# Kernel tuning notes

Measured on AMD Instinct MI355X. Metric: run time of the kernel, lower is better.

Reference implementation:

```python
import math
import jax, jax.numpy as jnp
from jax import lax

D_MODEL = 2048
BATCH = 4
SEQ = 8192
DEPTH = 1
DEC_BATCH = 8
DEC_SEQ = 64
PAST_LEN = 2048

CHUNK = 64
NORM_EPS = 1e-6
MLA_HEADS = 16
Q_LORA = 512
KV_LORA = 512
QK_NOPE = 128
QK_ROPE = 64
V_HEAD = 128
ROPE_THETA = 10000.0
Q_BLOCK = 128
SSD_INNER = 2 * D_MODEL
SSD_HEADDIM = 64
SSD_HEADS = SSD_INNER // SSD_HEADDIM
SSD_GROUPS = 8
SSD_STATE = 128
SSD_CONV = 4
SSD_CHUNK = CHUNK
CONV_DIM = SSD_INNER + 2 * SSD_GROUPS * SSD_STATE
D_FF = 5632
FFN_CONV = 3
OFF_Q = 0
OFF_KV = OFF_Q + Q_LORA
OFF_Z = OFF_KV + KV_LORA + QK_ROPE
OFF_XBC = OFF_Z + SSD_INNER
OFF_DT = OFF_XBC + CONV_DIM
OFF_GATE = OFF_DT + SSD_HEADS
IN_DIM = OFF_GATE + 2 * D_MODEL


def rmsnorm(x, g):
    xf = x.astype(jnp.float32)
    xf = xf * lax.rsqrt(jnp.mean(xf * xf, axis=-1, keepdims=True) + NORM_EPS)
    return (xf * g.astype(jnp.float32)).astype(x.dtype)


def rope(x, pos):
    half = x.shape[-1] // 2
    inv = ROPE_THETA ** (-jnp.arange(half, dtype=jnp.float32) / half)
    ang = pos.astype(jnp.float32)[:, None] * inv[None, :]
    shape = (1, pos.shape[0]) + (1,) * (x.ndim - 3) + (half,)
    cos = jnp.cos(ang).reshape(shape)
    sin = jnp.sin(ang).reshape(shape)
    xf = x.astype(jnp.float32)
    x1, x2 = xf[..., :half], xf[..., half:]
    return jnp.concatenate([x1 * cos - x2 * sin, x1 * sin + x2 * cos], axis=-1).astype(x.dtype)


def causal_dwconv(x, hist, w, b):
    K = w.shape[0]
    L = x.shape[1]
    xp = jnp.concatenate([hist.astype(x.dtype), x], axis=1)
    y = b + xp[:, 0:L] * w[0]
    for k in range(1, K):
        y = y + xp[:, k:k + L] * w[k]
    return y, xp[:, -(K - 1):]


def mla_queries(cq, q_norm_g, w_uq, pos):
    q = jnp.einsum('blr,rhd->blhd', rmsnorm(cq, q_norm_g), w_uq)
    return q[..., :QK_NOPE], rope(q[..., QK_NOPE:], pos)


def mla_latents(kv, kv_norm_g, pos):
    return rmsnorm(kv[..., :KV_LORA], kv_norm_g), rope(kv[..., KV_LORA:], pos)


def mla_expand(ckv, w_ukv):
    kvh = jnp.einsum('bsr,rhd->bshd', ckv, w_ukv)
    return kvh[..., :QK_NOPE], kvh[..., QK_NOPE:]


def mla_attend(qn, qp, kn, kp, v, mask):
    scale = (QK_NOPE + QK_ROPE) ** -0.5
    s = (jnp.einsum('bqhd,bkhd->bhqk', qn, kn, preferred_element_type=jnp.float32)
         + jnp.einsum('bqhr,bkr->bhqk', qp, kp, preferred_element_type=jnp.float32)) * scale
    if mask is not None:
        s = jnp.where(mask, s, -jnp.inf)
    p = jax.nn.softmax(s, axis=-1).astype(v.dtype)
    return jnp.einsum('bhqk,bkhd->bqhd', p, v)


def mla_prompt_attention(qn, qp, kn, kp, v):
    b, S = qn.shape[:2]
    nb = S // Q_BLOCK
    qn_b = jnp.moveaxis(qn.reshape(b, nb, Q_BLOCK, MLA_HEADS, QK_NOPE), 1, 0)
    qp_b = jnp.moveaxis(qp.reshape(b, nb, Q_BLOCK, MLA_HEADS, QK_ROPE), 1, 0)
    kchunk = jnp.arange(S) // CHUNK

    def blk(args):
        i, qn_i, qp_i = args
        qchunk = (i * Q_BLOCK + jnp.arange(Q_BLOCK)) // CHUNK
        mask = kchunk[None, :] <= qchunk[:, None]
        return mla_attend(qn_i, qp_i, kn, kp, v, mask)

    out = lax.map(blk, (jnp.arange(nb), qn_b, qp_b))
    return jnp.moveaxis(out, 0, 1).reshape(b, S, MLA_HEADS, V_HEAD)


def ssd_scan(x, dt, A, Bm, Cm, h0):
    f32 = jnp.float32
    b, L = x.shape[:2]
    Q = SSD_CHUNK if L % SSD_CHUNK == 0 else L
    nc = L // Q
    Hg = SSD_HEADS // SSD_GROUPS
    xdt = (x.astype(f32) * dt[..., None]).reshape(b, nc, Q, SSD_GROUPS, Hg, SSD_HEADDIM)
    a = (dt * A).reshape(b, nc, Q, SSD_GROUPS, Hg)
    Bc = Bm.astype(f32).reshape(b, nc, Q, SSD_GROUPS, SSD_STATE)
    Cc = Cm.astype(f32).reshape(b, nc, Q, SSD_GROUPS, SSD_STATE)
    xs = (jnp.moveaxis(xdt, 1, 0), jnp.moveaxis(a, 1, 0), jnp.moveaxis(Bc, 1, 0), jnp.moveaxis(Cc, 1, 0))
    causal = jnp.tril(jnp.ones((Q, Q), dtype=bool))[None, :, :, None, None]

    def step(h, inp):
        xc, ac, bc, cc = inp
        acum = jnp.cumsum(ac, axis=1)
        seg = acum[:, :, None] - acum[:, None, :]
        Lm = jnp.exp(jnp.where(causal, seg, -jnp.inf))
        cb = jnp.einsum('bign,bjgn->bijg', cc, bc)
        y = jnp.einsum('bijg,bijgh,bjghp->bighp', cb, Lm, xc)
        y = y + jnp.einsum('bign,bghpn->bighp', cc, h) * jnp.exp(acum)[..., None]
        decay = jnp.exp(acum[:, -1:] - acum)
        h = h * jnp.exp(acum[:, -1])[..., None, None] + jnp.einsum('bjgn,bjgh,bjghp->bghpn', bc, decay, xc)
        return h, y

    h_init = h0.astype(f32).reshape(b, SSD_GROUPS, Hg, SSD_HEADDIM, SSD_STATE)
    h, ys = lax.scan(step, h_init, xs)
    y = jnp.moveaxis(ys, 0, 1).reshape(b, L, SSD_HEADS, SSD_HEADDIM)
    return y, h.reshape(b, SSD_HEADS, SSD_HEADDIM, SSD_STATE)


def encoder_layer(x, pos, ckv_past, kpe_past, sconv_hist, ssd_h0, fconv_hist, p):
    b, L, _ = x.shape
    f32 = jnp.float32
    u = rmsnorm(x, p['pre_mix_g'])
    proj = jnp.einsum('bld,de->ble', u, p['w_in'])

    qn, qp = mla_queries(proj[..., OFF_Q:OFF_KV], p['q_norm_g'], p['w_uq'], pos)
    ckv, kpe = mla_latents(proj[..., OFF_KV:OFF_Z], p['kv_norm_g'], pos)
    if ckv_past is None:
        kn, v = mla_expand(ckv, p['w_ukv'])
        att = mla_prompt_attention(qn, qp, kn, kpe, v)
    else:
        ckv_all = jnp.concatenate([ckv_past.astype(ckv.dtype), ckv], axis=1)
        kpe_all = jnp.concatenate([kpe_past.astype(kpe.dtype), kpe], axis=1)
        kn, v = mla_expand(ckv_all, p['w_ukv'])
        att = mla_attend(qn, qp, kn, kpe_all, v, None)
    o_mla = att.reshape(b, L, MLA_HEADS * V_HEAD) @ p['w_o_mla']

    z = proj[..., OFF_Z:OFF_XBC]
    xbc, sconv_tail = causal_dwconv(proj[..., OFF_XBC:OFF_DT], sconv_hist, p['ssd_conv_w'], p['ssd_conv_b'])
    xbc = jax.nn.silu(xbc)
    xs = xbc[..., :SSD_INNER].reshape(b, L, SSD_HEADS, SSD_HEADDIM)
    Bm = xbc[..., SSD_INNER:SSD_INNER + SSD_GROUPS * SSD_STATE].reshape(b, L, SSD_GROUPS, SSD_STATE)
    Cm = xbc[..., SSD_INNER + SSD_GROUPS * SSD_STATE:].reshape(b, L, SSD_GROUPS, SSD_STATE)
    dt = jax.nn.softplus(proj[..., OFF_DT:OFF_GATE].astype(f32) + p['ssd_dt_bias'].astype(f32))
    A = -jnp.exp(p['ssd_A_log'].astype(f32))
    y, h_new = ssd_scan(xs, dt, A, Bm, Cm, ssd_h0)
    y = y + xs.astype(f32) * p['ssd_D'].astype(f32)[:, None]
    y = y.reshape(b, L, SSD_INNER) * jax.nn.silu(z.astype(f32))
    yg = y.reshape(b, L, SSD_GROUPS, SSD_INNER // SSD_GROUPS)
    yg = yg * lax.rsqrt(jnp.mean(yg * yg, axis=-1, keepdims=True) + NORM_EPS)
    y = (yg.reshape(b, L, SSD_INNER) * p['ssd_norm_g'].astype(f32)).astype(x.dtype)
    o_ssd = y @ p['w_o_ssd']

    g_a = jax.nn.sigmoid(proj[..., OFF_GATE:OFF_GATE + D_MODEL])
    g_b = jax.nn.sigmoid(proj[..., OFF_GATE + D_MODEL:])
    mix = (g_a * o_mla + g_b * o_ssd) @ p['w_out']
    x = x + rmsnorm(mix, p['post_mix_g'])

    up = rmsnorm(x, p['pre_ffn_g']) @ p['w_up']
    upc, fconv_tail = causal_dwconv(up, fconv_hist, p['ffn_conv_w'], p['ffn_conv_b'])
    hdn = jax.nn.silu(upc[..., :D_FF]) * upc[..., D_FF:]
    x = x + rmsnorm(hdn @ p['w_down'], p['post_ffn_g'])
    return x, ckv, kpe, sconv_tail, h_new.astype(x.dtype), fconv_tail


def setup_inputs(seed: int = 0) -> dict:
    key = jax.random.key(seed)
    ks = iter(jax.random.split(key, 40))
    f32 = jnp.float32

    def nrm(shape, scale=1.0):
        return jax.random.normal(next(ks), shape, f32) * scale

    def gain(n):
        return 1.0 + 0.02 * nrm((DEPTH, n))

    dt0 = jnp.exp(jax.random.uniform(next(ks), (DEPTH, SSD_HEADS), f32, math.log(1e-3), math.log(1e-1)))
    dt_bias = dt0 + jnp.log(-jnp.expm1(-dt0))
    a_log = jnp.log(jax.random.uniform(next(ks), (DEPTH, SSD_HEADS), f32, 1.0, 16.0))
    return {
        'x_prompt': nrm((BATCH, SEQ, D_MODEL)),
        'x_sample': nrm((DEC_BATCH, DEC_SEQ, D_MODEL)),
        'cache_mla_ckv': nrm((DEPTH, DEC_BATCH, PAST_LEN, KV_LORA)),
        'cache_mla_kpe': nrm((DEPTH, DEC_BATCH, PAST_LEN, QK_ROPE)),
        'state_ssd_conv': nrm((DEPTH, DEC_BATCH, SSD_CONV - 1, CONV_DIM)),
        'state_ssd': nrm((DEPTH, DEC_BATCH, SSD_HEADS, SSD_HEADDIM, SSD_STATE), 0.1),
        'state_ffn_conv': nrm((DEPTH, DEC_BATCH, FFN_CONV - 1, 2 * D_FF)),
        'pre_mix_g': gain(D_MODEL),
        'w_in': nrm((DEPTH, D_MODEL, IN_DIM), D_MODEL ** -0.5),
        'q_norm_g': gain(Q_LORA),
        'w_uq': nrm((DEPTH, Q_LORA, MLA_HEADS, QK_NOPE + QK_ROPE), Q_LORA ** -0.5),
        'kv_norm_g': gain(KV_LORA),
        'w_ukv': nrm((DEPTH, KV_LORA, MLA_HEADS, QK_NOPE + V_HEAD), KV_LORA ** -0.5),
        'ssd_conv_w': nrm((DEPTH, SSD_CONV, CONV_DIM), SSD_CONV ** -0.5),
        'ssd_conv_b': nrm((DEPTH, CONV_DIM), 0.02),
        'ssd_dt_bias': dt_bias,
        'ssd_A_log': a_log,
        'ssd_D': 1.0 + 0.1 * nrm((DEPTH, SSD_HEADS)),
        'ssd_norm_g': gain(SSD_INNER),
        'w_o_mla': nrm((DEPTH, MLA_HEADS * V_HEAD, D_MODEL), (MLA_HEADS * V_HEAD) ** -0.5),
        'w_o_ssd': nrm((DEPTH, SSD_INNER, D_MODEL), SSD_INNER ** -0.5),
        'w_out': nrm((DEPTH, D_MODEL, D_MODEL), D_MODEL ** -0.5),
        'post_mix_g': gain(D_MODEL),
        'pre_ffn_g': gain(D_MODEL),
        'w_up': nrm((DEPTH, D_MODEL, 2 * D_FF), D_MODEL ** -0.5),
        'ffn_conv_w': nrm((DEPTH, FFN_CONV, 2 * D_FF), FFN_CONV ** -0.5),
        'ffn_conv_b': nrm((DEPTH, 2 * D_FF), 0.02),
        'w_down': nrm((DEPTH, D_FF, D_MODEL), D_FF ** -0.5),
        'post_ffn_g': gain(D_MODEL),
    }


def reference(x_prompt, x_sample, cache_mla_ckv, cache_mla_kpe, state_ssd_conv, state_ssd, state_ffn_conv,
              pre_mix_g, w_in, q_norm_g, w_uq, kv_norm_g, w_ukv, ssd_conv_w, ssd_conv_b, ssd_dt_bias,
              ssd_A_log, ssd_D, ssd_norm_g, w_o_mla, w_o_ssd, w_out, post_mix_g, pre_ffn_g, w_up,
              ffn_conv_w, ffn_conv_b, w_down, post_ffn_g):
    bp, S, _ = x_prompt.shape
# ... rest of the reference not shown
```

## Files before the change

### kernel.hip

```cpp
#include <hip/hip_runtime.h>
#include <hip/hip_cooperative_groups.h>
#include <cstdio>
#include <cstdint>
namespace cg = cooperative_groups;

constexpr int DM = 2048, SEQP = 8192, NBP = 4, NBS = 8, LSAMP = 64, PAST = 2048;
constexpr int MP = NBP * SEQP;
constexpr int MS = NBS * LSAMP;
constexpr int MT = MP + MS;
constexpr int KVS = PAST + LSAMP;
constexpr int KVR = MP + NBS * KVS;
constexpr int QLORA = 512, KVLORA = 512, ROPE = 64, NOPE = 128, VHD = 128, NH = 16;
constexpr int SSD_IN = 4096, SSD_H = 64, SSD_P = 64, SSD_G = 8, SSD_N = 128, CONVD = 6144;
constexpr int DFF = 5632;
constexpr int OFF_Q = 0, OFF_KV = 512, OFF_Z = 1088, OFF_XBC = 5184, OFF_DT = 11328, OFF_GATE = 11392, IN_DIM = 15488;
constexpr int S1N = 1280;
constexpr int S2N = 10240;
constexpr int S3N = 4096;
constexpr int WIN_ROWS = S1N + S2N + S3N;
constexpr float EPS = 1e-6f;
constexpr float QSCALE = 0.07216878364870322f * 1.4426950408889634f;

constexpr size_t O_Y = 0;
constexpr size_t O_CKV_P = (size_t)MT * DM;
// ... 96 lines not shown
};

__device__ __forceinline__ unsigned cvt_pk_bf16(float lo, float hi) { return pk2(lo, hi); }
__device__ __forceinline__ u32x4 pack8(f32x4 v0, f32x4 v1) { u32x4 w; w.x = cvt_pk_bf16(v0[0], v0[1]); w.y = cvt_pk_bf16(v0[2], v0[3]); w.z = cvt_pk_bf16(v1[0], v1[1]); w.w = cvt_pk_bf16(v1[2], v1[3]); return w; }

struct EpiF32 {
    static constexpr bool PERM = false, AFTER_DRAIN = false;
    float* O; int ldc;
    __device__ __forceinline__ void operator()(const f32x4 (&acc)[2][2][4][2], const Unit& u, int wr, int wc, int fr, int fq) const {
        const int row0 = u.pm * BM + wr * 64 + fr, col0 = u.pn * BM + wc * 32 + 4 * fq;
#pragma unroll
        for (int ai = 0; ai < 2; ++ai)
#pragma unroll
            for (int m = 0; m < 4; ++m) { float* rowp = O + (size_t)(row0 + ai * HALF + m * 16) * ldc + col0;
#pragma unroll
                for (int bj = 0; bj < 2; ++bj)
#pragma unroll
                    for (int n = 0; n < 2; ++n) *(f32x4*)(rowp + bj * HALF + n * 16) = acc[ai][bj][m][n]; }
    }
};

template <int ACT, int HALO> struct EpiBf16S {
    static constexpr bool PERM = true, AFTER_DRAIN = false;
    bf16_t* O0; int ld0; int pn_split; bf16_t* O1; int ld1; bf16_t* halo; int ldh; float scale; int nt = 0;
    __device__ __forceinline__ void operator()(const f32x4 (&acc)[2][2][4][2], const Unit& u, int wr, int wc, int fr, int fq) const {
        const int row0 = u.pm * BM + wr * 64 + fr;
        bf16_t* base; int ld, colt;
        if (u.pn < pn_split) { base = O0; ld = ld0; colt = u.pn * BM; } else { base = O1; ld = ld1; colt = (u.pn - pn_split) * BM; }
        const int col0 = colt + wc * 32 + 8 * fq, gcol0 = u.pn * BM + wc * 32 + 8 * fq;
#pragma unroll
        for (int ai = 0; ai < 2; ++ai)
#pragma unroll
            for (int m = 0; m < 4; ++m) { const int row = row0 + ai * HALF + m * 16; bf16_t* rowp = base + (size_t)row * ld + col0;
#pragma unroll
                for (int bj = 0; bj < 2; ++bj) { f32x4 v0 = acc[ai][bj][m][0], v1 = acc[ai][bj][m][1];
                    if (ACT == 1) {
#pragma unroll
                        for (int e = 0; e < 4; ++e) { v0[e] = sigmoidf_(v0[e]); v1[e] = sigmoidf_(v1[e]); } }
                    v0 = v0 * scale; v1 = v1 * scale;
                    const u32x4 w = pack8(v0, v1);
                    if (nt) __builtin_nontemporal_store(w, (u32x4*)(rowp + bj * HALF)); else *(u32x4*)(rowp + bj * HALF) = w;
                    if (HALO > 0) { if (m == 3 && fr >= 16 - HALO) *(u32x4*)(halo + ((size_t)(row >> 6) * HALO + (fr - (16 - HALO))) * ldh + gcol0 + bj * HALF) = w; }
                } }
    }
};

struct EpiQ {
    static constexpr bool PERM = true, AFTER_DRAIN = false;
    bf16_t* QN; bf16_t* QPp; const float* tab;
    __device__ __forceinline__ void operator()(const f32x4 (&acc)[2][2][4][2], const Unit& u, int wr, int wc, int fr, int fq) const {
        const int row0 = u.pm * BM + wr * 64 + fr;
        if (u.pn < 8) {
            const int col0 = u.pn * BM + wc * 32 + 8 * fq;
#pragma unroll
            for (int ai = 0; ai < 2; ++ai)
#pragma unroll
                for (int m = 0; m < 4; ++m) { bf16_t* rowp = QN + (size_t)(row0 + ai * HALF + m * 16) * 2048 + col0;
#pragma unroll
                    for (int bj = 0; bj < 2; ++bj) *(u32x4*)(rowp + bj * HALF) = pack8(acc[ai][bj][m][0] * QSCALE, acc[ai][bj][m][1] * QSCALE); }
        } else {
            const int t = u.pn - 8, s = 4 * (wc & 1) + fq;
#pragma unroll
            for (int ai = 0; ai < 2; ++ai)
#pragma unroll
// ... 289 lines not shown
    const int c = lane & 7;
#pragma unroll
    for (int j = 0; j < 4; ++j) { const int n = (lane >> 3) + 8 * j; const LAS float* s = scr + (8 * c) * 33 + n;
        u32x4 o; o.x = pk2(s[0 * 33], s[1 * 33]); o.y = pk2(s[2 * 33], s[3 * 33]); o.z = pk2(s[4 * 33], s[5 * 33]); o.w = pk2(s[6 * 33], s[7 * 33]);
        *(u32x4*)(WT + (size_t)dst_row(mat, n0 + n) * K + k0 + 8 * c) = o; }
    asm volatile("s_waitcnt lgkmcnt(0)" ::: "memory");
}
__device__ __forceinline__ void rms_row_bf16(const float* xrow, const float* g, bf16* orow, int lane) {
    const f32x4* xr = (const f32x4*)xrow + lane; const f32x4* gr = (const f32x4*)g + lane;
    f32x4 v[8]; float s = 0.f;
#pragma unroll
    for (int j = 0; j < 8; ++j) { v[j] = __builtin_nontemporal_load(xr + 64 * j); s += (v[j].x * v[j].x + v[j].y * v[j].y) + (v[j].z * v[j].z + v[j].w * v[j].w); }
    const float rstd = 1.0f / sqrtf(wave_sum(s) * (1.f / DM) + EPS);
    u32x2* o8 = (u32x2*)orow + lane;
#pragma unroll
    for (int j = 0; j < 8; ++j) { const f32x4 gg = gr[64 * j]; u32x2 w; w.x = pk2(v[j].x * rstd * gg.x, v[j].y * rstd * gg.y); w.y = pk2(v[j].z * rstd * gg.z, v[j].w * rstd * gg.w); o8[64 * j] = w; }
}
__device__ __forceinline__ const float* x_row(const Frame& F, int r) { return r < MP ? F.in[0] + (size_t)r * DM : F.in[1] + (size_t)(r - MP) * DM; }

__device__ __forceinline__ void p0_prologue(Frame& F) {
    LAS float* scr = (LAS float*)(F.lds + F.wave * 16384);
    const int gw = blockIdx.x * NWAVES + F.wave, NGW = F.G * NWAVES;
    constexpr int I0 = 32 * (IN_DIM / 32), I1 = 8 * 96, I2 = 8 * 128, I3 = 32 * 64, I4 = 64 * 64, I5 = 32 * 64, I6 = 32 * 352, I7 = 88 * 64;
    constexpr int NITEMS = I0 + I1 + I2 + I3 + I4 + I5 + I6 + I7;
    unsigned char* ws = F.ws;
    for (int it = gw; it < NITEMS; it += NGW) {
        int r = it;
        if (r < I0) { p0_transpose_item(F.in[8], 2048, IN_DIM, (bf16*)(ws + WS_WIN), 0, nullptr, scr, r, F.lane); continue; } r -= I0;
        if (r < I1) { p0_transpose_item(F.in[10], 512, 3072, (bf16*)(ws + WS_WUQ), 1, nullptr, scr, r, F.lane); continue; } r -= I1;
        if (r < I2) { p0_transpose_item(F.in[12], 512, 4096, (bf16*)(ws + WS_WUKV), 2, nullptr, scr, r, F.lane); continue; } r -= I2;
        if (r < I3) { p0_transpose_item(F.in[19], 2048, 2048, (bf16*)(ws + WS_WOMLA), 3, nullptr, scr, r, F.lane); continue; } r -= I3;
        if (r < I4) { p0_transpose_item(F.in[20], 4096, 2048, (bf16*)(ws + WS_WOSSD), 3, F.in[18], scr, r, F.lane); continue; } r -= I4;
        if (r < I5) { p0_transpose_item(F.in[21], 2048, 2048, (bf16*)(ws + WS_WOUT), 3, nullptr, scr, r, F.lane); continue; } r -= I5;
        if (r < I6) { p0_transpose_item(F.in[24], 2048, 2 * DFF, (bf16*)(ws + WS_WUP), 3, nullptr, scr, r, F.lane); continue; } r -= I6;
        p0_transpose_item(F.in[27], DFF, 2048, (bf16*)(ws + WS_WDN), 3, nullptr, scr, r, F.lane);
    }
    for (int m = gw; m < MT; m += NGW) rms_row_bf16(x_row(F, m), F.in[7], (bf16*)(ws + WS_U) + (size_t)m * DM, F.lane);
    { float* tab = (float*)(ws + WS_ROPE); const int gt = blockIdx.x * 512 + F.tid, NT = F.G * 512;
        for (int e = gt; e < (SEQP + LSAMP) * 32; e += NT) { const int pi = e >> 5, i = e & 31; const int pos = pi < SEQP ? pi : PAST + (pi - SEQP);
            const float inv = powf(10000.0f, -(float)i * (1.0f / 32.0f)); const float a = (float)pos * inv;
            tab[pi * 64 + i] = cosf(a); tab[pi * 64 + 32 + i] = sinf(a); } }
    { const int gt = blockIdx.x * 512 + F.tid, NT = F.G * 512;
        bf16* ckvb = (bf16*)(ws + WS_CKVB); bf16* kpeb = (bf16*)(ws + WS_KPEB);
        for (int e = gt; e < NBS * PAST * 128; e += NT) { const int row = e >> 7, c4 = e & 127; const int b = row / PAST, t = row - b * PAST;
            const f32x4 v = __builtin_nontemporal_load((const f32x4*)F.in[2] + (size_t)row * 128 + c4); u32x2 w; w.x = pk2(v.x, v.y); w.y = pk2(v.z, v.w);
            *((u32x2*)(ckvb + (size_t)(MP + b * KVS + t) * 512) + c4) = w; }
        for (int e = gt; e < NBS * PAST * 16; e += NT) { const int row = e >> 4, c4 = e & 15; const int b = row / PAST, t = row - b * PAST;
            const f32x4 v = *((const f32x4*)F.in[3] + (size_t)row * 16 + c4); u32x2 w; w.x = pk2(v.x, v.y); w.y = pk2(v.z, v.w);
            *((u32x2*)(kpeb + (size_t)(MP + b * KVS + t) * 64) + c4) = w; } }
}

__device__ __forceinline__ void p0b_ffn_weights(Frame& F, int wg, int nwg) {
    LAS float* scr = (LAS float*)(F.lds + F.wave * 16384);
    constexpr int I6 = 32 * 352, I7 = 88 * 64;
    for (int it = wg * NWAVES + F.wave; it < I6 + I7; it += nwg * NWAVES) {
        if (it < I6) p0_transpose_item(F.in[24], 2048, 2 * DFF, (bf16*)(F.ws + WS_WUP), 3, nullptr, scr, it, F.lane);
        else p0_transpose_item(F.in[27], DFF, 2048, (bf16*)(F.ws + WS_WDN), 3, nullptr, scr, it - I6, F.lane);
    }
// ... 79 lines not shown
    for (int ks = 0; ks < 4; ++ks) {
        u32x4 w;
        if (ks < 2) { w.x = pk2(p0[8 * ks + 0], p0[8 * ks + 1]); w.y = pk2(p0[8 * ks + 2], p0[8 * ks + 3]); w.z = pk2(p0[8 * ks + 4], p0[8 * ks + 5]); w.w = pk2(p0[8 * ks + 6], p0[8 * ks + 7]); }
        else { const int k2 = ks - 2; w.x = pk2(p1[8 * k2 + 0], p1[8 * k2 + 1]); w.y = pk2(p1[8 * k2 + 2], p1[8 * k2 + 3]); w.z = pk2(p1[8 * k2 + 4], p1[8 * k2 + 5]); w.w = pk2(p1[8 * k2 + 6], p1[8 * k2 + 7]); }
        const bf16x8 pf = __builtin_bit_cast(bf16x8, w);
#pragma unroll
        for (int b = 0; b < 4; ++b) {
            const v4i16_t lo = __builtin_amdgcn_ds_read_tr16_b64_v4i16((LAS v4i16_t*)(sb + AT_V + ks * 4096 + vlo[b]));
            const v4i16_t hi = __builtin_amdgcn_ds_read_tr16_b64_v4i16((LAS v4i16_t*)(sb + AT_V + ks * 4096 + vhi[b]));
            const bf16x8 af = {lo[0], lo[1], lo[2], lo[3], hi[0], hi[1], hi[2], hi[3]};
            o[b] = __builtin_amdgcn_mfma_f32_32x32x16_bf16(af, pf, o[b], 0, 0, 0);
        }
    }
}

__device__ __forceinline__ void attn_unit(LAS unsigned char* lds, const bf16* QN, const bf16* QP, const bf16* KN, const bf16* KPE, const bf16* V, bf16* O,
                                          int q_row0, int kv_row0, int h, int NT, int ntw, int tid, int wave, int lane) {
    const int r32 = lane & 31, hh = lane >> 5;
    bf16x8 qr[12];
    if (ntw > 0) {
        const bf16* qn = QN + (size_t)(q_row0 + 32 * wave + r32) * 2048 + h * 128 + 8 * hh;
        const bf16* qp = QP + (size_t)(q_row0 + 32 * wave + r32) * 1024 + h * 64 + 8 * hh;
#pragma unroll
        for (int s = 0; s < 8; ++s) qr[s] = __builtin_nontemporal_load((const bf16x8*)(qn + 16 * s));
#pragma unroll
        for (int s = 0; s < 4; ++s) qr[8 + s] = __builtin_nontemporal_load((const bf16x8*)(qp + 16 * s));
    }
    asm volatile("" : "+v"(qr[0]), "+v"(qr[1]), "+v"(qr[2]), "+v"(qr[3]), "+v"(qr[4]), "+v"(qr[5]), "+v"(qr[6]), "+v"(qr[7]), "+v"(qr[8]), "+v"(qr[9]), "+v"(qr[10]), "+v"(qr[11]));
    const bf16* knsrc = KN + (size_t)kv_row0 * 2048 + h * 128;
    const bf16* vsrc = V + (size_t)kv_row0 * 2048 + h * 128;
    const bf16* kpsrc = KPE + (size_t)kv_row0 * 64;
    const int rowA = wave * 4 + (lane >> 4), chA = (lane & 15) ^ ((((lane >> 4) & 3) << 2) | (wave & 3));
    const int rowP = wave * 8 + (lane >> 3), chP = (lane & 7) ^ ((rowP >> 1) & 7);
    const int koff = rowA * 2048 + chA * 8, poff = rowP * 64 + chP * 8;
    const unsigned ldsw = (unsigned)(uintptr_t)lds + (unsigned)wave * 1024u;
#define AT_DMA(kt, st) do { const bf16* kb_ = knsrc + (size_t)(kt) * 64 * 2048; const bf16* vb_ = vsrc + (size_t)(kt) * 64 * 2048; const bf16* pb_ = kpsrc + (size_t)(kt) * 64 * 64; \
        const unsigned l_ = (unsigned)__builtin_amdgcn_readfirstlane((int)(ldsw + (unsigned)((st) * AT_STAGE))); \
        glds16(kb_ + koff, l_ + AT_KN); glds16(kb_ + koff + 32 * 2048, l_ + AT_KN + 8192); \
        glds16(vb_ + koff, l_ + AT_V); glds16(vb_ + koff + 32 * 2048, l_ + AT_V + 8192); \
        glds16(pb_ + poff, l_ + AT_KPE); } while (0)
    __syncthreads();
    AT_DMA(0, 0);
    if (NT > 1) { AT_DMA(1, 1); asm volatile("s_waitcnt vmcnt(5)" ::: "memory"); } else { asm volatile("s_waitcnt vmcnt(0)" ::: "memory"); }
    __builtin_amdgcn_s_barrier(); asm volatile("" ::: "memory");
    f32x16 o[4];
#pragma unroll
    for (int b = 0; b < 4; ++b)
#pragma unroll
        for (int r = 0; r < 16; ++r) o[b][r] = 0.f;
// ... 19 lines not shown
#undef AT_DMA
    if (ntw > 0) {
        const float lt = lrun + __shfl_xor(lrun, 32), inv = 1.0f / lt;
        bf16* orow = O + (size_t)(q_row0 + 32 * wave + r32) * 2048 + h * 128;
#pragma unroll
        for (int b = 0; b < 4; ++b)
#pragma unroll
            for (int rq = 0; rq < 4; ++rq) { u32x2 w; w.x = pk2(o[b][4 * rq] * inv, o[b][4 * rq + 1] * inv); w.y = pk2(o[b][4 * rq + 2] * inv, o[b][4 * rq + 3] * inv);
                *(u32x2*)(orow + 32 * b + 8 * rq + 4 * hh) = w; }
    }
}

__device__ __forceinline__ void p4_attention(Frame& F, bf16* Odummy) {
    unsigned char* ws = F.ws;
    const bf16* QN = (const bf16*)(ws + WS_QN); const bf16* QPp = (const bf16*)(ws + WS_QP); const bf16* KN = (const bf16*)(ws + WS_KN);
    const bf16* KPE = (const bf16*)(ws + WS_KPEB); const bf16* V = (const bf16*)(ws + WS_V); bf16* O = Odummy ? Odummy : (bf16*)(ws + WS_QN);
    const int bx = blockIdx.x; const int vcu = (F.G % 8 == 0) ? (bx % 8) * (F.G / 8) + bx / 8 : bx;
    for (int pr = vcu; pr < 1024; pr += F.G) {
        const int bh = pr >> 4, pp = pr & 15, b = bh >> 4, h = bh & 15;
#pragma unroll 1
        for (int i = 0; i < 2; ++i) { const int qb = i ? 31 - pp : pp;
            attn_unit(F.lds, QN, QPp, KN, KPE, V, O, b * SEQP + qb * 256, b * SEQP, h, 4 * (qb + 1), 4 * qb + (F.wave >> 1) + 1, F.tid, F.wave, F.lane); }
    }
    for (int su = vcu; su < NBS * NH; su += F.G) { const int b = su >> 4, h = su & 15;
        attn_unit(F.lds, QN, QPp, KN, KPE, V, O, MP + b * 64, MP + b * KVS, h, KVS / 64, F.wave < 2 ? KVS / 64 : 0, F.tid, F.wave, F.lane); }
}

__device__ __forceinline__ void p6a_conv(Frame& F) {
    const int gw = blockIdx.x * NWAVES + F.wave, NGW = F.G * NWAVES, lane = F.lane;
    bf16* X = (bf16*)(F.ws + WS_XBC); const bf16* XH = (const bf16*)(F.ws + WS_XH);
    const float* cw = F.in[13]; const float* cbv = F.in[14];
    constexpr int NCH = MT / 64, NSL = CONVD / 512;
    for (int u = gw; u < NCH * NSL; u += NGW) {
        const int ch = u / NSL, sl = u - ch * NSL, col = sl * 512 + lane * 8;
        float w[4][8], bs[8];
#pragma unroll
        for (int k = 0; k < 4; ++k) { const f32x4 a0 = *(const f32x4*)(cw + k * CONVD + col), a1 = *(const f32x4*)(cw + k * CONVD + col + 4);
#pragma unroll
            for (int e = 0; e < 4; ++e) { w[k][e] = a0[e]; w[k][4 + e] = a1[e]; } }
        { const f32x4 a0 = *(const f32x4*)(cbv + col), a1 = *(const f32x4*)(cbv + col + 4);
#pragma unroll
            for (int e = 0; e < 4; ++e) { bs[e] = a0[e]; bs[4 + e] = a1[e]; } }
        float h3[8], h2[8], h1[8];
        const bool first = ch < MP / 64 ? ((ch & 127) == 0) : true;
        const bool last = ch < MP / 64 ? ((ch & 127) == 127) : true;
        if (first) {
            if (ch < MP / 64) {
#pragma unroll
                for (int e = 0; e < 8; ++e) { h3[e] = 0.f; h2[e] = 0.f; h1[e] = 0.f; }
            } else { const float* hs = F.in[4] + (size_t)(ch - MP / 64) * 3 * CONVD + col;
#pragma unroll
                for (int e = 0; e < 8; ++e) { h3[e] = hs[e]; h2[e] = hs[CONVD + e]; h1[e] = hs[2 * CONVD + e]; } }
        } else { const bf16* hp = XH + (size_t)(ch - 1) * 3 * CONVD + col;
            const u32x4 x0 = *(const u32x4*)hp, x1 = *(const u32x4*)(hp + CONVD), x2 = *(const u32x4*)(hp + 2 * CONVD);
#pragma unroll
            for (int e = 0; e < 4; ++e) { h3[2 * e] = bflo(x0[e]); h3[2 * e + 1] = bfhi(x0[e]); h2[2 * e] = bflo(x1[e]); h2[2 * e + 1] = bfhi(x1[e]); h1[2 * e] = bflo(x2[e]); h1[2 * e + 1] = bfhi(x2[e]); } }
        float* oc = nullptr;
        if (last) oc = (ch < MP / 64 ? F.out + O_SCONV_P + (size_t)(ch >> 7) * 3 * CONVD : F.out + O_SCONV_S + (size_t)(ch - MP / 64) * 3 * CONVD) + col;
        bf16* xp = X + (size_t)ch * 64 * CONVD + col;
        for (int tb = 0; tb < 64; tb += 8) {
            u32x4 rv[8];
#pragma unroll
            for (int i = 0; i < 8; ++i) rv[i] = __builtin_nontemporal_load((const u32x4*)(xp + (size_t)(tb + i) * CONVD));
#pragma unroll
            for (int i = 0; i < 8; ++i) {
                float c0[8], o[8];
#pragma unroll
                for (int e = 0; e < 4; ++e) { c0[2 * e] = bflo(rv[i][e]); c0[2 * e + 1] = bfhi(rv[i][e]); }
#pragma unroll
                for (int e = 0; e < 8; ++e) { const float s = bs[e] + w[0][e] * h3[e] + w[1][e] * h2[e] + w[2][e] * h1[e] + w[3][e] * c0[e]; o[e] = siluf_(s); h3[e] = h2[e]; h2[e] = h1[e]; h1[e] = c0[e]; }
                u32x4 wv; wv.x = pk2(o[0], o[1]); wv.y = pk2(o[2], o[3]); wv.z = pk2(o[4], o[5]); wv.w = pk2(o[6], o[7]);
                *(u32x4*)(xp + (size_t)(tb + i) * CONVD) = wv;
                if (oc && tb + i >= 61) { float* o2 = oc + (size_t)(tb + i - 61) * CONVD;
#pragma unroll
                    for (int e = 0; e < 8; ++e) o2[e] = c0[e]; }
            }
        }
    }
}

constexpr int SD_BUF = 53248;
constexpr int SDB_XS = 0;
constexpr int SDB_XW = 9216;
constexpr int SDB_BS = 18432;
constexpr int SDB_CS = 35840;
constexpr int SD_MS = 2 * SD_BUF;
// ... 15 lines not shown
}
__device__ __forceinline__ f32x4 mm16_ta(const LAS unsigned char* At, int lda, const LAS unsigned char* B, int ldb, int nks, f32x4 acc, int lane) {
    const int i = lane & 15, kq = lane >> 4;
    const LAS unsigned char* a = At + (8 * kq + (i >> 2)) * lda + (i & 3) * 8; const LAS unsigned char* b = B + i * ldb + kq * 16;
#pragma unroll
    for (int ks = 0; ks < nks; ++ks) acc = __builtin_amdgcn_mfma_f32_16x16x32_bf16(tr8(a + ks * 32 * lda, 4 * lda), *(const LAS bf16x8*)(b + ks * 64), acc, 0, 0, 0);
    return acc;
}
__device__ __forceinline__ f32x4 mm16_tab(const LAS unsigned char* At, int lda, const LAS unsigned char* Bt, int ldb, int nks, f32x4 acc, int lane) {
    const int i = lane & 15, kq = lane >> 4;
    const LAS unsigned char* a = At + (8 * kq + (i >> 2)) * lda + (i & 3) * 8; const LAS unsigned char* b = Bt + (8 * kq + (i >> 2)) * ldb + (i & 3) * 8;
#pragma unroll
    for (int ks = 0; ks < nks; ++ks) acc = __builtin_amdgcn_mfma_f32_16x16x32_bf16(tr8(a + ks * 32 * lda, 4 * lda), tr8(b + ks * 32 * ldb, 4 * ldb), acc, 0, 0, 0);
    return acc;
}

struct SsdPre { u32x4 px, pb0, pb1, pc0, pc1; u32x2 zv[2]; float pdt; };
struct SsdCtx { const bf16* XBC; bf16* Z; const float* DT; float* SSQ; int row0, nchunks, h, cx, cb, cc; float Ah, Dh; };

struct SsdOff { unsigned x, b0, c0, dt, z0; };
__device__ __forceinline__ void ssd_load(const SsdCtx& X, const SsdOff& O, SsdPre& P, int c) {
    const size_t rb = (size_t)(X.row0 + c * 64);
    const char* xb = (const char*)(X.XBC + rb * CONVD); const char* db = (const char*)(X.DT + rb * 64); const char* zb = (const char*)(X.Z + rb * SSD_IN);
    P.px = __builtin_nontemporal_load((const u32x4*)(xb + O.x));
    P.pb0 = *(const u32x4*)(xb + O.b0); P.pb1 = *(const u32x4*)(xb + O.b0 + 32 * CONVD * 2);
    P.pc0 = *(const u32x4*)(xb + O.c0); P.pc1 = *(const u32x4*)(xb + O.c0 + 32 * CONVD * 2);
    P.pdt = *(const float*)(db + O.dt);
    P.zv[0] = __builtin_nontemporal_load((const u32x2*)(zb + O.z0)); P.zv[1] = __builtin_nontemporal_load((const u32x2*)(zb + O.z0 + 32));
}

template <int CUR> __device__ __forceinline__ void ssd_chunk(LAS unsigned char* L, const SsdCtx& X, const SsdOff& O, SsdPre& P, f32x4 (&Hacc)[4], int c, int tid, int lane, int wave) {
    const int xr = tid >> 3, xc = tid & 7, br = tid >> 4, bc = tid & 15, kq = lane >> 4, l15 = lane & 15, ib = wave >> 1, pbk0 = 2 * (wave & 1), pb = wave >> 1, nb0 = 4 * (wave & 1);
    const int rbase = X.row0 + c * 64;
    LAS unsigned char* SB = L + CUR * SD_BUF;
    const float dtv = P.pdt; float acum = dtv * X.Ah;
#define DPP_ADD(ctrl, rmask) acum += __builtin_bit_cast(float, __builtin_amdgcn_update_dpp(0, __builtin_bit_cast(int, acum), ctrl, rmask, 0xf, false))
    DPP_ADD(0x111, 0xf); DPP_ADD(0x112, 0xf); DPP_ADD(0x114, 0xf); DPP_ADD(0x118, 0xf); DPP_ADD(0x142, 0xa); DPP_ADD(0x143, 0xc);
#undef DPP_ADD
    const float aL = __builtin_bit_cast(float, __builtin_amdgcn_readlane(__builtin_bit_cast(int, acum), 63));
    LAS float* AW = (LAS float*)(L + SD_AW + wave * 512); AW[lane] = acum; AW[64 + lane] = dtv;
    { const float sx = __shfl(dtv, xr) * __expf(aL - __shfl(acum, xr)); const u32x4 px = P.px;
        *(LAS u32x4*)(SB + SDB_XS + xr * 144 + xc * 16) = px;
        u32x4 w; w.x = pk2(bflo(px.x) * sx, bfhi(px.x) * sx); w.y = pk2(bflo(px.y) * sx, bfhi(px.y) * sx); w.z = pk2(bflo(px.z) * sx, bfhi(px.z) * sx); w.w = pk2(bflo(px.w) * sx, bfhi(px.w) * sx);
        *(LAS u32x4*)(SB + SDB_XW + xr * 144 + xc * 16) = w;
        *(LAS u32x4*)(SB + SDB_BS + br * 272 + bc * 16) = P.pb0; *(LAS u32x4*)(SB + SDB_BS + (br + 32) * 272 + bc * 16) = P.pb1;
        *(LAS u32x4*)(SB + SDB_CS + br * 272 + bc * 16) = P.pc0; *(LAS u32x4*)(SB + SDB_CS + (br + 32) * 272 + bc * 16) = P.pc1; }
    const u32x2 zv0 = P.zv[0], zv1 = P.zv[1];
    LBAR();
    if (c + 2 < X.nchunks) ssd_load(X, O, P, c + 2);
    {
        bf16x8 fc[4], fb[2][4], fxw[2], fbt[4][2];
// ... 287 lines not shown
#define PHMASK 0xFFFF
#endif
#define IN(k) (((PHMASK >> (k)) & 1) && lo <= (k) && (k) < hi)
#define SEAM(k) do { if (IN(k) && IN((k) + 1)) GSYNC(); } while (0)
    if (hi < 0) grid.sync();
    using namespace pg8;
    const int bx = (int)blockIdx.x;
    if (IN(0)) { p0_prologue(F);
#if defined(PROBE_P0)
        __syncthreads(); p0_prologue(F);
#endif
    } SEAM(0);
    if (IN(1)) {
        Gemm g{(const bf16_t*)(ws + WS_U), (const bf16_t*)(ws + WS_WIN), MT, S1N, 2048}; StaticOrder S; S.init(MT, S1N, F.G, bx);
        EpiF32 E{(float*)(ws + WS_P1), S1N};
        gemm_phase<EpiF32, StaticOrder, GEMM_ALIGN, GEMM_SP2>(F.lds, g, S, E);
    } SEAM(1);
    if (IN(2)) { p2_mla_prep(F); } SEAM(2);
    if (IN(3)) {
        { Gemm g{(const bf16_t*)(ws + WS_CQN), (const bf16_t*)(ws + WS_WUQ), MT, 3072, 512}; StaticOrder S; S.init(MT, 3072, F.G, bx);
          EpiQ E{(bf16_t*)(ws + WS_QN), (bf16_t*)(ws + WS_QP), (const float*)(ws + WS_ROPE)};
          gemm_phase<EpiQ, StaticOrder, GEMM_ALIGN, GEMM_SP2>(F.lds, g, S, E); }
        { Gemm g{(const bf16_t*)(ws + WS_CKVB), (const bf16_t*)(ws + WS_WUKV), KVR, 4096, 512}; StaticOrder S; S.init(KVR, 4096, F.G, F.G - 1 - bx);
          EpiBf16S<0, 0> E{(bf16_t*)(ws + WS_KN), 2048, 8, (bf16_t*)(ws + WS_V), 2048, nullptr, 0, 1.0f, 1};
          gemm_phase<EpiBf16S<0, 0>, StaticOrder, GEMM_ALIGN, GEMM_SP2>(F.lds, g, S, E); }
    } SEAM(3);
    if (IN(4)) {
#if defined(PROBE_ATT2)
        p4_attention(F, (bf16*)(F.out + O_Y));
#endif
        p4_attention(F, nullptr); } SEAM(4);
    if (IN(5)) {
        { Gemm g{(const bf16_t*)(ws + WS_QN), (const bf16_t*)(ws + WS_WOMLA), MT, 2048, 2048}; StaticOrder S; S.init(MT, 2048, F.G, bx);
          EpiBf16S<0, 0> E{(bf16_t*)(F.out + O_Y), 2048, 1 << 20, nullptr, 0, nullptr, 0, 1.0f};
          gemm_phase<EpiBf16S<0, 0>, StaticOrder, GEMM_ALIGN, GEMM_SP2>(F.lds, g, S, E); }
        { Gemm g{(const bf16_t*)(ws + WS_U), (const bf16_t*)(ws + WS_WIN) + (size_t)S1N * 2048, MT, 4096, 2048}; StaticOrder S; S.init(MT, 4096, F.G, F.G - 1 - bx);
          EpiBf16S<0, 0> E{(bf16_t*)(ws + WS_Z), 4096, 1 << 20, nullptr, 0, nullptr, 0, 1.0f, 1};
          gemm_phase<EpiBf16S<0, 0>, StaticOrder, GEMM_ALIGN, GEMM_SP2>(F.lds, g, S, E); }
    } SEAM(5);
    if (IN(6)) {
        Gemm g{(const bf16_t*)(ws + WS_U), (const bf16_t*)(ws + WS_WIN) + (size_t)(S1N + 4096) * 2048, MT, 6144, 2048}; StaticOrder S; S.init(MT, 6144, F.G, bx);
        EpiBf16S<0, 3> E{(bf16_t*)(ws + WS_XBC), 6144, 1 << 20, nullptr, 0, (bf16_t*)(ws + WS_XH), 6144, 1.0f, 1};
        gemm_phase<EpiBf16S<0, 3>, StaticOrder, GEMM_ALIGN, GEMM_SP2>(F.lds, g, S, E);
    } SEAM(6);
    if (IN(7)) { p6a_conv(F); GSYNC();
        p6_ssd(F); } SEAM(7);
    if (IN(8)) { p7_ynorm(F); } SEAM(8);
    if (IN(9)) {
        { Gemm g{(const bf16_t*)(ws + WS_Z), (const bf16_t*)(ws + WS_WOSSD), MP, 2048, 4096}; StaticOrder S; S.init(MP, 2048, F.G, bx);
          EpiBf16S<0, 0> E{(bf16_t*)(ws + WS_OSSD), 2048, 1 << 20, nullptr, 0, nullptr, 0, 1.0f};
          gemm_phase<EpiBf16S<0, 0>, StaticOrder, GEMM_ALIGN, GEMM_SP2>(F.lds, g, S, E); }
        { Gemm g{(const bf16_t*)(ws + WS_Z) + (size_t)MP * 4096, (const bf16_t*)(ws + WS_WOSSD), MS, 8 * 2048, 512, 4096, 8, 512}; StaticOrder S; S.init(MS, 8 * 2048, F.G, F.G - 1 - bx);
          EpiF32 E{(float*)(ws + WS_XH), 8 * 2048};
          gemm_phase<EpiF32, StaticOrder, GEMM_ALIGN, GEMM_SP2>(F.lds, g, S, E); }
    } SEAM(9);
    if (IN(10)) {
        p9b_ossd_sample(F); GSYNC();
        { Gemm g{(const bf16_t*)(ws + WS_U), (const bf16_t*)(ws + WS_WIN) + (size_t)(S1N + S2N) * 2048, MT, 4096, 2048}; StaticOrder S; S.init(MT, 4096, F.G, bx);
          EpiGateMerge E{(bf16_t*)(ws + WS_MRG), (const bf16_t*)(F.out + O_Y), (const bf16_t*)(ws + WS_OSSD)};
          gemm_phase<EpiGateMerge, StaticOrder, GEMM_ALIGN, GEMM_SP2>(F.lds, g, S, E); }
        GSYNC();
        { Gemm g{(const bf16_t*)(ws + WS_MRG), (const bf16_t*)(ws + WS_WOUT), MP, 2048, 2048}; StaticOrder S; S.init(MP, 2048, F.G, bx);
          EpiBf16S<0, 0> E{(bf16_t*)(ws + WS_Z), 2048, 1 << 20, nullptr, 0, nullptr, 0, 1.0f};
          gemm_phase<EpiBf16S<0, 0>, StaticOrder, GEMM_ALIGN, GEMM_SP2>(F.lds, g, S, E); }
        { Gemm g{(const bf16_t*)(ws + WS_MRG) + (size_t)MP * 2048, (const bf16_t*)(ws + WS_WOUT), MS, 8 * 2048, 256, 2048, 8, 256}; StaticOrder S; S.init(MS, 8 * 2048, F.G, F.G - 1 - bx);
          EpiF32 E{(float*)(ws + WS_XH), 8 * 2048};
          gemm_phase<EpiF32, StaticOrder, GEMM_ALIGN, GEMM_SP2>(F.lds, g, S, E); }
    } SEAM(10);
    if (IN(11)) { p10_x1(F); } SEAM(11);
    if (IN(12)) {
        Gemm g{(const bf16_t*)(ws + WS_U), (const bf16_t*)(ws + WS_WUP), MT, 2 * DFF, 2048}; StaticOrder S; S.init(MT, 2 * DFF, F.G, bx);
        EpiBf16S<0, 2> E{(bf16_t*)(ws + WS_UPA), DFF, DFF / 256, (bf16_t*)(ws + WS_UPB), DFF, (bf16_t*)(ws + WS_HALO), 2 * DFF, 1.0f, 1};
        gemm_phase<EpiBf16S<0, 2>, StaticOrder, GEMM_ALIGN, GEMM_SP2>(F.lds, g, S, E);
    } SEAM(12);
    if (IN(13)) { p12_convgate(F); } SEAM(13);
    if (IN(14)) {
        { Gemm g{(const bf16_t*)(ws + WS_UPA), (const bf16_t*)(ws + WS_WDN), MP, 2048, DFF}; StaticOrder S; S.init(MP, 2048, F.G, bx);
          EpiBf16S<0, 0> E{(bf16_t*)(ws + WS_DN), 2048, 1 << 20, nullptr, 0, nullptr, 0, 1.0f};
          gemm_phase<EpiBf16S<0, 0>, StaticOrder, GEMM_ALIGN, GEMM_SP2>(F.lds, g, S, E); }
        { Gemm g{(const bf16_t*)(ws + WS_UPA) + (size_t)MP * DFF, (const bf16_t*)(ws + WS_WDN), MS, 11 * 2048, 512, DFF, 8, 512}; StaticOrder S; S.init(MS, 11 * 2048, F.G, F.G - 1 - bx);
          EpiF32 E{(float*)(ws + WS_XH), 11 * 2048};
          gemm_phase<EpiF32, StaticOrder, GEMM_ALIGN, GEMM_SP2>(F.lds, g, S, E); }
    } SEAM(14);
#if defined(PROBE_SYNC)
    for (int q_ = 0; q_ < 16; ++q_) GSYNC();
#endif
    if (IN(15)) { p14_final(F); }
#undef IN
#undef SEAM
}

extern "C" void kernel_launch(void* const* d_in, const int* in_sizes, int n_in, void* d_out, int out_size, void* d_ws, size_t ws_size, hipStream_t stream) {
    static int grid = 0;
    if (grid == 0) {
        if (n_in != 29 || (size_t)out_size != O_TOTAL || ws_size < WS_END) { fprintf(stderr, "kernel_launch: unexpected shapes: n_in %d out %d ws %zu (need >= %zu)\n", n_in, out_size, ws_size, (size_t)WS_END); grid = -1; return; }
// ... 22 lines not shown
```

Measured before the change: 8.490 ms.

## Overlap FFN weight transposes with sample attention and drop nontemporal hints

```diff
diff --git a/kernel.hip b/kernel.hip
--- a/kernel.hip
+++ b/kernel.hip
@@ -142,7 +142,7 @@
 
 template <int ACT, int HALO> struct EpiBf16S {
     static constexpr bool PERM = true, AFTER_DRAIN = false;
-    bf16_t* O0; int ld0; int pn_split; bf16_t* O1; int ld1; bf16_t* halo; int ldh; float scale; int nt = 0;
+    bf16_t* O0; int ld0; int pn_split; bf16_t* O1; int ld1; bf16_t* halo; int ldh; float scale;
     __device__ __forceinline__ void operator()(const f32x4 (&acc)[2][2][4][2], const Unit& u, int wr, int wc, int fr, int fq) const {
         const int row0 = u.pm * BM + wr * 64 + fr;
         bf16_t* base; int ld, colt;
@@ -159,7 +159,7 @@
                         for (int e = 0; e < 4; ++e) { v0[e] = sigmoidf_(v0[e]); v1[e] = sigmoidf_(v1[e]); } }
                     v0 = v0 * scale; v1 = v1 * scale;
                     const u32x4 w = pack8(v0, v1);
-                    if (nt) __builtin_nontemporal_store(w, (u32x4*)(rowp + bj * HALF)); else *(u32x4*)(rowp + bj * HALF) = w;
+                    *(u32x4*)(rowp + bj * HALF) = w;
                     if (HALO > 0) { if (m == 3 && fr >= 16 - HALO) *(u32x4*)(halo + ((size_t)(row >> 6) * HALO + (fr - (16 - HALO))) * ldh + gcol0 + bj * HALF) = w; }
                 } }
     }
@@ -495,7 +495,7 @@
     LAS float* scr = (LAS float*)(F.lds + F.wave * 16384);
     const int gw = blockIdx.x * NWAVES + F.wave, NGW = F.G * NWAVES;
     constexpr int I0 = 32 * (IN_DIM / 32), I1 = 8 * 96, I2 = 8 * 128, I3 = 32 * 64, I4 = 64 * 64, I5 = 32 * 64, I6 = 32 * 352, I7 = 88 * 64;
-    constexpr int NITEMS = I0 + I1 + I2 + I3 + I4 + I5 + I6 + I7;
+    constexpr int NITEMS = I0 + I1 + I2 + I3 + I4 + I5;
     unsigned char* ws = F.ws;
     for (int it = gw; it < NITEMS; it += NGW) {
         int r = it;
@@ -504,9 +504,7 @@
         if (r < I2) { p0_transpose_item(F.in[12], 512, 4096, (bf16*)(ws + WS_WUKV), 2, nullptr, scr, r, F.lane); continue; } r -= I2;
         if (r < I3) { p0_transpose_item(F.in[19], 2048, 2048, (bf16*)(ws + WS_WOMLA), 3, nullptr, scr, r, F.lane); continue; } r -= I3;
         if (r < I4) { p0_transpose_item(F.in[20], 4096, 2048, (bf16*)(ws + WS_WOSSD), 3, F.in[18], scr, r, F.lane); continue; } r -= I4;
-        if (r < I5) { p0_transpose_item(F.in[21], 2048, 2048, (bf16*)(ws + WS_WOUT), 3, nullptr, scr, r, F.lane); continue; } r -= I5;
-        if (r < I6) { p0_transpose_item(F.in[24], 2048, 2 * DFF, (bf16*)(ws + WS_WUP), 3, nullptr, scr, r, F.lane); continue; } r -= I6;
-        p0_transpose_item(F.in[27], DFF, 2048, (bf16*)(ws + WS_WDN), 3, nullptr, scr, r, F.lane);
+        p0_transpose_item(F.in[21], 2048, 2048, (bf16*)(ws + WS_WOUT), 3, nullptr, scr, r, F.lane);
     }
     for (int m = gw; m < MT; m += NGW) rms_row_bf16(x_row(F, m), F.in[7], (bf16*)(ws + WS_U) + (size_t)m * DM, F.lane);
     { float* tab = (float*)(ws + WS_ROPE); const int gt = blockIdx.x * 512 + F.tid, NT = F.G * 512;
@@ -632,9 +630,9 @@
         const bf16* qn = QN + (size_t)(q_row0 + 32 * wave + r32) * 2048 + h * 128 + 8 * hh;
         const bf16* qp = QP + (size_t)(q_row0 + 32 * wave + r32) * 1024 + h * 64 + 8 * hh;
 #pragma unroll
-        for (int s = 0; s < 8; ++s) qr[s] = __builtin_nontemporal_load((const bf16x8*)(qn + 16 * s));
-#pragma unroll
-        for (int s = 0; s < 4; ++s) qr[8 + s] = __builtin_nontemporal_load((const bf16x8*)(qp + 16 * s));
+        for (int s = 0; s < 8; ++s) qr[s] = *(const bf16x8*)(qn + 16 * s);
+#pragma unroll
+        for (int s = 0; s < 4; ++s) qr[8 + s] = *(const bf16x8*)(qp + 16 * s);
     }
     asm volatile("" : "+v"(qr[0]), "+v"(qr[1]), "+v"(qr[2]), "+v"(qr[3]), "+v"(qr[4]), "+v"(qr[5]), "+v"(qr[6]), "+v"(qr[7]), "+v"(qr[8]), "+v"(qr[9]), "+v"(qr[10]), "+v"(qr[11]));
     const bf16* knsrc = KN + (size_t)kv_row0 * 2048 + h * 128;
@@ -700,8 +698,10 @@
         for (int i = 0; i < 2; ++i) { const int qb = i ? 31 - pp : pp;
             attn_unit(F.lds, QN, QPp, KN, KPE, V, O, b * SEQP + qb * 256, b * SEQP, h, 4 * (qb + 1), 4 * qb + (F.wave >> 1) + 1, F.tid, F.wave, F.lane); }
     }
+    if (vcu >= NBS * NH && F.G > NBS * NH) { __syncthreads(); p0b_ffn_weights(F, vcu - NBS * NH, F.G - NBS * NH); }
     for (int su = vcu; su < NBS * NH; su += F.G) { const int b = su >> 4, h = su & 15;
         attn_unit(F.lds, QN, QPp, KN, KPE, V, O, MP + b * 64, MP + b * KVS, h, KVS / 64, F.wave < 2 ? KVS / 64 : 0, F.tid, F.wave, F.lane); }
+    if (F.G <= NBS * NH) { __syncthreads(); p0b_ffn_weights(F, vcu, F.G); }
 }
 
 __device__ __forceinline__ void p6a_conv(Frame& F) {
@@ -739,7 +739,7 @@
         for (int tb = 0; tb < 64; tb += 8) {
             u32x4 rv[8];
 #pragma unroll
-            for (int i = 0; i < 8; ++i) rv[i] = __builtin_nontemporal_load((const u32x4*)(xp + (size_t)(tb + i) * CONVD));
+            for (int i = 0; i < 8; ++i) rv[i] = *(const u32x4*)(xp + (size_t)(tb + i) * CONVD);
 #pragma unroll
             for (int i = 0; i < 8; ++i) {
                 float c0[8], o[8];
@@ -801,11 +801,11 @@
 __device__ __forceinline__ void ssd_load(const SsdCtx& X, const SsdOff& O, SsdPre& P, int c) {
     const size_t rb = (size_t)(X.row0 + c * 64);
     const char* xb = (const char*)(X.XBC + rb * CONVD); const char* db = (const char*)(X.DT + rb * 64); const char* zb = (const char*)(X.Z + rb * SSD_IN);
-    P.px = __builtin_nontemporal_load((const u32x4*)(xb + O.x));
+    P.px = *(const u32x4*)(xb + O.x);
     P.pb0 = *(const u32x4*)(xb + O.b0); P.pb1 = *(const u32x4*)(xb + O.b0 + 32 * CONVD * 2);
     P.pc0 = *(const u32x4*)(xb + O.c0); P.pc1 = *(const u32x4*)(xb + O.c0 + 32 * CONVD * 2);
     P.pdt = *(const float*)(db + O.dt);
-    P.zv[0] = __builtin_nontemporal_load((const u32x2*)(zb + O.z0)); P.zv[1] = __builtin_nontemporal_load((const u32x2*)(zb + O.z0 + 32));
+    P.zv[0] = *(const u32x2*)(zb + O.z0); P.zv[1] = *(const u32x2*)(zb + O.z0 + 32);
 }
 
 template <int CUR> __device__ __forceinline__ void ssd_chunk(LAS unsigned char* L, const SsdCtx& X, const SsdOff& O, SsdPre& P, f32x4 (&Hacc)[4], int c, int tid, int lane, int wave) {
@@ -1139,7 +1139,7 @@
           EpiQ E{(bf16_t*)(ws + WS_QN), (bf16_t*)(ws + WS_QP), (const float*)(ws + WS_ROPE)};
           gemm_phase<EpiQ, StaticOrder, GEMM_ALIGN, GEMM_SP2>(F.lds, g, S, E); }
         { Gemm g{(const bf16_t*)(ws + WS_CKVB), (const bf16_t*)(ws + WS_WUKV), KVR, 4096, 512}; StaticOrder S; S.init(KVR, 4096, F.G, F.G - 1 - bx);
-          EpiBf16S<0, 0> E{(bf16_t*)(ws + WS_KN), 2048, 8, (bf16_t*)(ws + WS_V), 2048, nullptr, 0, 1.0f, 1};
+          EpiBf16S<0, 0> E{(bf16_t*)(ws + WS_KN), 2048, 8, (bf16_t*)(ws + WS_V), 2048, nullptr, 0, 1.0f};
           gemm_phase<EpiBf16S<0, 0>, StaticOrder, GEMM_ALIGN, GEMM_SP2>(F.lds, g, S, E); }
     } SEAM(3);
     if (IN(4)) {
@@ -1152,12 +1152,12 @@
           EpiBf16S<0, 0> E{(bf16_t*)(F.out + O_Y), 2048, 1 << 20, nullptr, 0, nullptr, 0, 1.0f};
           gemm_phase<EpiBf16S<0, 0>, StaticOrder, GEMM_ALIGN, GEMM_SP2>(F.lds, g, S, E); }
         { Gemm g{(const bf16_t*)(ws + WS_U), (const bf16_t*)(ws + WS_WIN) + (size_t)S1N * 2048, MT, 4096, 2048}; StaticOrder S; S.init(MT, 4096, F.G, F.G - 1 - bx);
-          EpiBf16S<0, 0> E{(bf16_t*)(ws + WS_Z), 4096, 1 << 20, nullptr, 0, nullptr, 0, 1.0f, 1};
+          EpiBf16S<0, 0> E{(bf16_t*)(ws + WS_Z), 4096, 1 << 20, nullptr, 0, nullptr, 0, 1.0f};
           gemm_phase<EpiBf16S<0, 0>, StaticOrder, GEMM_ALIGN, GEMM_SP2>(F.lds, g, S, E); }
     } SEAM(5);
     if (IN(6)) {
         Gemm g{(const bf16_t*)(ws + WS_U), (const bf16_t*)(ws + WS_WIN) + (size_t)(S1N + 4096) * 2048, MT, 6144, 2048}; StaticOrder S; S.init(MT, 6144, F.G, bx);
-        EpiBf16S<0, 3> E{(bf16_t*)(ws + WS_XBC), 6144, 1 << 20, nullptr, 0, (bf16_t*)(ws + WS_XH), 6144, 1.0f, 1};
+        EpiBf16S<0, 3> E{(bf16_t*)(ws + WS_XBC), 6144, 1 << 20, nullptr, 0, (bf16_t*)(ws + WS_XH), 6144, 1.0f};
         gemm_phase<EpiBf16S<0, 3>, StaticOrder, GEMM_ALIGN, GEMM_SP2>(F.lds, g, S, E);
     } SEAM(6);
     if (IN(7)) { p6a_conv(F); GSYNC();
@@ -1187,7 +1187,7 @@
     if (IN(11)) { p10_x1(F); } SEAM(11);
     if (IN(12)) {
         Gemm g{(const bf16_t*)(ws + WS_U), (const bf16_t*)(ws + WS_WUP), MT, 2 * DFF, 2048}; StaticOrder S; S.init(MT, 2 * DFF, F.G, bx);
-        EpiBf16S<0, 2> E{(bf16_t*)(ws + WS_UPA), DFF, DFF / 256, (bf16_t*)(ws + WS_UPB), DFF, (bf16_t*)(ws + WS_HALO), 2 * DFF, 1.0f, 1};
+        EpiBf16S<0, 2> E{(bf16_t*)(ws + WS_UPA), DFF, DFF / 256, (bf16_t*)(ws + WS_UPB), DFF, (bf16_t*)(ws + WS_HALO), 2 * DFF, 1.0f};
         gemm_phase<EpiBf16S<0, 2>, StaticOrder, GEMM_ALIGN, GEMM_SP2>(F.lds, g, S, E);
     } SEAM(12);
     if (IN(13)) { p12_convgate(F); } SEAM(13);
```

After: 8.436 ms. No clear change (-0.6%).
